# Performance work log

Measured on AMD Instinct MI355X. Metric: run time of the kernel, lower is better.

## Reference

```python
"""Hybrid decoder trunk: DEPTH layers, each one pre-RMSNorm mixer sub-layer with four parallel head groups.

Each layer: h = RMSNorm(x); ONE combined input projection h @ w_in whose columns are partitioned among
  A  Conformer convolution module (GLU -> causal depthwise conv width 31 -> group LayerNorm -> swish -> pointwise)
  B  sliding-window GQA (window 128) with learned per-head sinks, QK-norm and shared T5 relative bias, banded blocks
  C  Griffin RG-LRU (width-4 causal conv -> block-diagonal gates -> gated linear recurrence via associative scan)
  D  gated linear attention (GLA) with low-rank forget gate, chunked form
Every branch output is multiplied by its own SiLU gate path (Mamba-style widening), the four branch outputs are
concatenated (each 256 wide) and passed through ONE output projection, added to the residual stream.

Inputs: x (BATCH, SEQ, D_MODEL) float32 plus per-layer parameters stacked on a leading DEPTH axis,
and one T5 bias table (N_BUCKETS, B_HEADS) shared by all layers. Output: (BATCH, SEQ, D_MODEL).
"""
import math
import jax, jax.numpy as jnp
from jax import lax
import numpy as np

D_MODEL = 1024
BATCH = 4
SEQ = 4096
DEPTH = 4

D_MIX = D_MODEL
W_GROUP = D_MIX // 4
EPS = 1e-6
CONV_A_WIDTH = 31
A_GROUPS = 4
B_HEADS = 4
B_KV_HEADS = 2
B_HEAD_DIM = W_GROUP // B_HEADS
WINDOW = 128
BLOCK = 128
N_BUCKETS = 32
MAX_DISTANCE = 128
CONV_C_WIDTH = 4
C_BLOCKS = 4
C_BLOCK_DIM = W_GROUP // C_BLOCKS
LRU_C = 8.0
D_HEADS = 4
D_KEY_DIM = (W_GROUP // 2) // D_HEADS
D_VAL_DIM = W_GROUP // D_HEADS
GATE_RANK = 16
GATE_TAU = 16.0
CHUNK = 64

SPLIT_SIZES = [
    W_GROUP, W_GROUP, W_GROUP,
    B_HEADS * B_HEAD_DIM, B_KV_HEADS * B_HEAD_DIM, B_KV_HEADS * B_HEAD_DIM, W_GROUP,
    W_GROUP, W_GROUP,
    D_HEADS * D_KEY_DIM, D_HEADS * D_KEY_DIM, D_HEADS * D_VAL_DIM, GATE_RANK, W_GROUP,
]
IN_COLS = int(sum(SPLIT_SIZES))
SPLIT_POINTS = [int(v) for v in np.cumsum(SPLIT_SIZES)[:-1]]


def rmsnorm(x, g):
    xf = x.astype(jnp.float32)
    y = xf * lax.rsqrt(jnp.mean(xf * xf, axis=-1, keepdims=True) + EPS)
    return (y * g.astype(jnp.float32)).astype(x.dtype)


def causal_dwconv(x, w, b):
    k = w.shape[0]
    y = lax.conv_general_dilated(x, w[:, None, :].astype(x.dtype), window_strides=(1,),
                                 padding=[(k - 1, 0)], dimension_numbers=("NWC", "WIO", "NWC"),
                                 feature_group_count=x.shape[-1])
    return y + b.astype(x.dtype)


def conformer_conv(val, glu, w_dw, b_dw, ln_g, ln_b, w_pw):
    u = val * jax.nn.sigmoid(glu)
    u = causal_dwconv(u, w_dw, b_dw)
    bsz, t, c = u.shape
    ug = u.reshape(bsz, t, A_GROUPS, c // A_GROUPS).astype(jnp.float32)
    mu = jnp.mean(ug, axis=-1, keepdims=True)
    var = jnp.mean(jnp.square(ug - mu), axis=-1, keepdims=True)
    ug = ((ug - mu) * lax.rsqrt(var + EPS)).reshape(bsz, t, c)
    u = (ug * ln_g.astype(jnp.float32) + ln_b.astype(jnp.float32)).astype(val.dtype)
    return jax.nn.silu(u) @ w_pw


def t5_bucket(dist):
    max_exact = N_BUCKETS // 2
    d = jnp.maximum(dist, 1).astype(jnp.float32)
    large = max_exact + (jnp.log(d / max_exact) / math.log(MAX_DISTANCE / max_exact)
                         * (N_BUCKETS - max_exact)).astype(jnp.int32)
    large = jnp.minimum(large, N_BUCKETS - 1)
    return jnp.where(dist < max_exact, dist, large)


def swa_sink_attention(q, k, v, q_g, k_g, sinks, bias):
    bsz, t, _ = q.shape
    nb = t // BLOCK
    grp = B_HEADS // B_KV_HEADS
    q = rmsnorm(q.reshape(bsz, t, B_KV_HEADS, grp, B_HEAD_DIM), q_g)
    k = rmsnorm(k.reshape(bsz, t, B_KV_HEADS, B_HEAD_DIM), k_g)
    v = v.reshape(bsz, t, B_KV_HEADS, B_HEAD_DIM)
    qb = q.reshape(bsz, nb, BLOCK, B_KV_HEADS, grp, B_HEAD_DIM)

    def band(z):
        prev = jnp.pad(z, ((0, 0), (BLOCK, 0), (0, 0), (0, 0)))[:, :t]
        shp = (bsz, nb, BLOCK, B_KV_HEADS, B_HEAD_DIM)
        return jnp.concatenate([prev.reshape(shp), z.reshape(shp)], axis=2)

    kb, vb = band(k), band(v)
    s = jnp.einsum('bnqhgd,bnkhd->bnhgqk', qb, kb,
                   preferred_element_type=jnp.float32) * (B_HEAD_DIM ** -0.5)
    s = s + bias.reshape(B_KV_HEADS, grp, BLOCK, 2 * BLOCK).astype(jnp.float32)[None, None]
    qi = jnp.arange(BLOCK)[:, None]
    kj = jnp.arange(2 * BLOCK)[None, :]
    dist = qi + BLOCK - kj
    keypos = jnp.arange(nb)[:, None, None] * BLOCK - BLOCK + kj[None]
    valid = (dist >= 0)[None] & (dist < WINDOW)[None] & (keypos >= 0)
    s = jnp.where(valid[None, :, None, None], s, -jnp.inf)
    sink = sinks.reshape(B_KV_HEADS, grp).astype(jnp.float32)[None, None, :, :, None, None]
    m = jnp.maximum(jnp.max(s, axis=-1, keepdims=True), sink)
    p = jnp.exp(s - m)
    p = p / (jnp.sum(p, axis=-1, keepdims=True) + jnp.exp(sink - m))
    o = jnp.einsum('bnhgqk,bnkhd->bnqhgd', p.astype(v.dtype), vb)
    return o.reshape(bsz, t, B_HEADS * B_HEAD_DIM)


def rg_lru(xc, conv_w, conv_b, w_r, b_r, w_i, b_i, lam):
    x = causal_dwconv(xc, conv_w, conv_b)
    bsz, t, c = x.shape
    xb = x.reshape(bsz, t, C_BLOCKS, C_BLOCK_DIM)
    r = jax.nn.sigmoid(jnp.einsum('btnc,ncd->btnd', xb, w_r).reshape(bsz, t, c) + b_r)
    i = jax.nn.sigmoid(jnp.einsum('btnc,ncd->btnd', xb, w_i).reshape(bsz, t, c) + b_i)
    log_a = (-LRU_C * r.astype(jnp.float32)) * jax.nn.softplus(-lam.astype(jnp.float32))
    a = jnp.exp(log_a)
    u = jnp.sqrt(-jnp.expm1(2.0 * log_a)) * (i * x).astype(jnp.float32)

    def combine(left, right):
        a1, b1 = left
        a2, b2 = right
        return a1 * a2, a2 * b1 + b2

    _, h = lax.associative_scan(combine, (a, u), axis=1)
    return h.astype(x.dtype)


def gla(q, k, v, lr, w_up, b_up, norm_g):
    bsz, t, _ = q.shape
    nc = t // CHUNK
    f32 = jnp.float32
    g = jax.nn.log_sigmoid((lr @ w_up + b_up).astype(f32)) / GATE_TAU
    q = q.reshape(bsz, nc, CHUNK, D_HEADS, D_KEY_DIM).astype(f32) * (D_KEY_DIM ** -0.5)
    k = k.reshape(bsz, nc, CHUNK, D_HEADS, D_KEY_DIM).astype(f32)
    vv = v.reshape(bsz, nc, CHUNK, D_HEADS, D_VAL_DIM).astype(f32)
    g = g.reshape(bsz, nc, CHUNK, D_HEADS, D_KEY_DIM)
    b = jnp.cumsum(g, axis=2)
    b_last = b[:, :, -1:]
    q_t = q * jnp.exp(b)
    k_t = k * jnp.exp(-b)
    k_end = k * jnp.exp(b_last - b)
    causal = jnp.tril(jnp.ones((CHUNK, CHUNK), f32))
    att = jnp.einsum('bnihd,bnjhd->bnhij', q_t, k_t) * causal
    o_intra = jnp.einsum('bnhij,bnjhe->bnihe', att, vv)
    d_state = jnp.einsum('bnjhd,bnjhe->bnhde', k_end, vv)
    decay = jnp.exp(b_last[:, :, 0])

    def step(state, inp):
        ds, dec = inp
        return state * dec[..., None] + ds, state

    s0 = jnp.zeros((bsz, D_HEADS, D_KEY_DIM, D_VAL_DIM), f32)
    _, s_prev = lax.scan(step, s0, (jnp.moveaxis(d_state, 1, 0), jnp.moveaxis(decay, 1, 0)))
    s_prev = jnp.moveaxis(s_prev, 0, 1)
    o_inter = jnp.einsum('bnihd,bnhde->bnihe', q_t, s_prev)
    o = (o_intra + o_inter).reshape(bsz, t, D_HEADS, D_VAL_DIM)
    o = rmsnorm(o, norm_g)
    return o.reshape(bsz, t, D_HEADS * D_VAL_DIM).astype(v.dtype)


def setup_inputs(seed: int = 0) -> dict:
    key = jax.random.key(seed)
    ks = jax.random.split(key, 24)
    f32 = jnp.float32
    nrm = lambda k, shp, s: jax.random.normal(k, shp, f32) * s
    a0 = jax.random.uniform(ks[20], (DEPTH, W_GROUP), f32, 0.9, 0.999)
    base = a0 ** (1.0 / LRU_C)
    return {
        "x": jax.random.normal(ks[0], (BATCH, SEQ, D_MODEL), f32),
        "norm_g": 1.0 + nrm(ks[1], (DEPTH, D_MODEL), 0.02),
        "w_in": nrm(ks[2], (DEPTH, D_MODEL, IN_COLS), D_MODEL ** -0.5),
        "a_conv_w": nrm(ks[3], (DEPTH, CONV_A_WIDTH, W_GROUP), CONV_A_WIDTH ** -0.5),
        "a_conv_b": nrm(ks[4], (DEPTH, W_GROUP), 0.01),
        "a_ln_g": 1.0 + nrm(ks[5], (DEPTH, W_GROUP), 0.02),
        "a_ln_b": nrm(ks[6], (DEPTH, W_GROUP), 0.01),
        "a_pw": nrm(ks[7], (DEPTH, W_GROUP, W_GROUP), W_GROUP ** -0.5),
        "b_q_g": 1.0 + nrm(ks[8], (DEPTH, B_HEAD_DIM), 0.02),
        "b_k_g": 1.0 + nrm(ks[9], (DEPTH, B_HEAD_DIM), 0.02),
        "b_sinks": nrm(ks[10], (DEPTH, B_HEADS), 0.5),
        "rel_bias": nrm(ks[11], (N_BUCKETS, B_HEADS), 0.5),
        "c_conv_w": nrm(ks[12], (DEPTH, CONV_C_WIDTH, W_GROUP), CONV_C_WIDTH ** -0.5),
        "c_conv_b": nrm(ks[13], (DEPTH, W_GROUP), 0.01),
        "c_w_r": nrm(ks[14], (DEPTH, C_BLOCKS, C_BLOCK_DIM, C_BLOCK_DIM), C_BLOCK_DIM ** -0.5),
        "c_b_r": nrm(ks[15], (DEPTH, W_GROUP), 0.01),
        "c_w_i": nrm(ks[16], (DEPTH, C_BLOCKS, C_BLOCK_DIM, C_BLOCK_DIM), C_BLOCK_DIM ** -0.5),
        "c_b_i": nrm(ks[17], (DEPTH, W_GROUP), 0.01),
        "c_lambda": jnp.log(base) - jnp.log1p(-base),
        "d_w_up": nrm(ks[18], (DEPTH, GATE_RANK, D_HEADS * D_KEY_DIM), GATE_RANK ** -0.5),
        "d_b_up": nrm(ks[19], (DEPTH, D_HEADS * D_KEY_DIM), 0.01),
        "d_norm_g": 1.0 + nrm(ks[21], (DEPTH, D_VAL_DIM), 0.02),
        "w_out": nrm(ks[22], (DEPTH, D_MIX, D_MODEL), 0.5 * D_MIX ** -0.5),
    }


def reference(x, norm_g, w_in, a_conv_w, a_conv_b, a_ln_g, a_ln_b, a_pw, b_q_g, b_k_g, b_sinks,
              rel_bias, c_conv_w, c_conv_b, c_w_r, c_b_r, c_w_i, c_b_i, c_lambda, d_w_up, d_b_up,
              d_norm_g, w_out):
    dist = jnp.arange(BLOCK)[:, None] + BLOCK - jnp.arange(2 * BLOCK)[None, :]
    bucket = t5_bucket(jnp.clip(dist, 0, None))
    bias = jnp.transpose(rel_bias[bucket], (2, 0, 1))
    for l in range(DEPTH):
        h = rmsnorm(x, norm_g[l])
        proj = h @ w_in[l]
        (a_val, a_glu, a_gate, bq, bk, bv, b_gate, c_x, c_gate,
         dq, dk, dv, d_lr, d_gate) = jnp.split(proj, SPLIT_POINTS, axis=-1)
        ya = conformer_conv(a_val, a_glu, a_conv_w[l], a_conv_b[l], a_ln_g[l], a_ln_b[l], a_pw[l]) * jax.nn.silu(a_gate)
        yb = swa_sink_attention(bq, bk, bv, b_q_g[l], b_k_g[l], b_sinks[l], bias) * jax.nn.silu(b_gate)
        yc = rg_lru(c_x, c_conv_w[l], c_conv_b[l], c_w_r[l], c_b_r[l], c_w_i[l], c_b_i[l], c_lambda[l]) * jax.nn.silu(c_gate)
        yd = gla(dq, dk, dv, d_lr, d_w_up[l], d_b_up[l], d_norm_g[l]) * jax.nn.silu(d_gate)
        y = jnp.concatenate([ya, yb, yc, yd], axis=-1)
        x = x + y @ w_out[l]
    return x
```

## Files before the change

kernel.hip:

```cpp
#include <hip/hip_runtime.h>
#include <cstdio>
#include <cstdint>
template <int CTRL> __device__ __forceinline__ float dpp(float x) { return __builtin_bit_cast(float, __builtin_amdgcn_mov_dpp(__builtin_bit_cast(int, x), CTRL, 0xf, 0xf, true)); }
constexpr int DPP_XOR1 = 0xB1, DPP_XOR2 = 0x4E, DPP_XOR7 = 0x141, DPP_XOR8 = 0x128;
__device__ __forceinline__ float sum8(float v) { v += dpp<DPP_XOR1>(v); v += dpp<DPP_XOR2>(v); v += dpp<DPP_XOR7>(v); return v; }
__device__ __forceinline__ float sum16(float v) { v = sum8(v); v += dpp<DPP_XOR8>(v); return v; }
__device__ __forceinline__ float xsum16(float x) { auto s = __builtin_amdgcn_permlane16_swap(__float_as_uint(x), __float_as_uint(x), false, false); return __uint_as_float(s[0]) + __uint_as_float(s[1]); }
__device__ __forceinline__ float xsum32(float x) { auto s = __builtin_amdgcn_permlane32_swap(__float_as_uint(x), __float_as_uint(x), false, false); return __uint_as_float(s[0]) + __uint_as_float(s[1]); }
__device__ __forceinline__ float xmax32(float x) { auto s = __builtin_amdgcn_permlane32_swap(__float_as_uint(x), __float_as_uint(x), false, false); return fmaxf(__uint_as_float(s[0]), __uint_as_float(s[1])); }
__device__ __forceinline__ float xget32(float x, int hi) { auto s = __builtin_amdgcn_permlane32_swap(__float_as_uint(x), __float_as_uint(x), false, false); return __uint_as_float(hi ? s[0] : s[1]); }
__device__ __forceinline__ float sum32(float v) { return xsum16(sum16(v)); }
namespace pg8 {
#define PG8_LAS __attribute__((address_space(3)))
typedef unsigned short bf16_t;
typedef short bf16x8 __attribute__((ext_vector_type(8)));
typedef float f32x4 __attribute__((ext_vector_type(4)));
typedef unsigned u32x4 __attribute__((ext_vector_type(4)));
constexpr int BM = 256, BK = 64, HALF = 128, HTB = HALF * BK * 2  , STAGE_BYTES = 8 * HTB, NXCD = 8, WGM = 8;

__host__ __device__ __forceinline__ int lds_byte(int r, int c) { const int st = (r >> 4) * 2 + (c >> 5), rr = r & 15, cc = c & 31, ob = rr * 64 + cc * 2; return st * 1024 + (ob ^ (((ob >> 9) & 1) << 5)); }
__host__ __device__ __forceinline__ void stage_rc(int b, int& R, int& C) { const int st = b / 1024, sb = b % 1024, swz = sb ^ (((sb >> 9) & 1) << 5); R = (st >> 1) * 16 + swz / 64; C = (st & 1) * 32 + (swz % 64) / 2; }
__host__ __device__ __forceinline__ int perm32(int rho) { const int n = rho >> 4, i = rho & 15; return 8 * (i >> 2) + 4 * n + (i & 3); }

struct Unit { int pm, pn; };
// ... 460 lines not shown
#pragma unroll
          for (int j = 0; j < 8; ++j) { q[8 * ks + j] = t8[j]; ss = fmaf(t8[j], t8[j], ss); } }
      ss = xsum32(ss);
      const float rs = rsq(ss * (1.f / 64.f) + EPS) * 0.125f;
#pragma unroll
      for (int ks = 0; ks < 4; ++ks) { float t8[8];
#pragma unroll
          for (int j = 0; j < 8; ++j) t8[j] = q[8 * ks + j] * rs * b_q_g[l * 64 + 16 * ks + 8 * h + j];
          qf[ks] = as_frag(pack8(t8)); } }
    u32x2 gwB[2][4];
#pragma unroll
    for (int et = 0; et < 2; ++et)
#pragma unroll
        for (int g4 = 0; g4 < 4; ++g4) gwB[et][g4] = *(const u32x2*)(PROJ + tokq * NP + PC_BGATE + head * 64 + 32 * et + 8 * g4 + 4 * h);
    f32x16 S[5];
    { const f32x4* bt = (const f32x4*)(WSP(float, WS_BIAS)) + (size_t)head * 5 * 4 * 64 + lane;
#pragma unroll
      for (int kt = 0; kt < 5; ++kt)
#pragma unroll
          for (int q4 = 0; q4 < 4; ++q4) { const f32x4 v = bt[(kt * 4 + q4) * 64]; S[kt][4 * q4 + 0] = v.x; S[kt][4 * q4 + 1] = v.y; S[kt][4 * q4 + 2] = v.z; S[kt][4 * q4 + 3] = v.w; } }
    __syncthreads();
#pragma unroll
    for (int kt = 0; kt < 5; ++kt) { const int kb = 32 * (s + kt);
#pragma unroll
        for (int ks = 0; ks < 4; ++ks) { const bf16x8 a = *(const LAS bf16x8*)(lds + (kb + r) * 144 + (16 * ks + 8 * h) * 2); S[kt] = MFMA32(a, qf[ks], S[kt]); } }
    const float sink = b_sinks[l * 4 + head]; float mx = sink;
#pragma unroll
    for (int kt = 0; kt < 5; ++kt) { const bool dead = (t0 == 0) && (s + kt < 4);
#pragma unroll
        for (int rg = 0; rg < 16; ++rg) { const float v = dead ? -INFINITY : S[kt][rg]; S[kt][rg] = v; mx = fmaxf(mx, v); } }
    mx = xmax32(mx);
    float sum = 0.f;
#pragma unroll
    for (int kt = 0; kt < 5; ++kt)
#pragma unroll
        for (int rg = 0; rg < 16; ++rg) { const float p = fexp(S[kt][rg] - mx); S[kt][rg] = p; sum += p; }
    sum = xsum32(sum);
    const float inv = 1.0f / (sum + fexp(sink - mx));
    f32x16 O[2]; O[0] = (f32x16)(0.f); O[1] = (f32x16)(0.f);
#define B_PV(kt, SP) do { const bf16x8 pf = frag_acc<8 * SP>(S[kt]); const int kb = 32 * (s + kt) + 16 * SP + 4 * h; \
        _Pragma("unroll") for (int et = 0; et < 2; ++et) { const LAS unsigned char* vp = lds + B_VT_OFF + (32 * et + r) * B_VT_STRIDE + kb * 2; \
            const u32x2 lo = *(const LAS u32x2*)vp, hi = *(const LAS u32x2*)(vp + 16); O[et] = MFMA32(as_frag((u32x4){lo.x, lo.y, hi.x, hi.y}), pf, O[et]); } } while (0)
#pragma unroll
    for (int kt = 0; kt < 5; ++kt) { B_PV(kt, 0); B_PV(kt, 1); }
#undef B_PV
#pragma unroll
    for (int et = 0; et < 2; ++et)
#pragma unroll
        for (int g4 = 0; g4 < 4; ++g4) { const int d = 32 * et + 8 * g4 + 4 * h; const u32x2 gw = gwB[et][g4];
            u32x2 o; o.x = pk2(O[et][4 * g4 + 0] * inv * silu(bf_lo(gw.x)), O[et][4 * g4 + 1] * inv * silu(bf_hi(gw.x))); o.y = pk2(O[et][4 * g4 + 2] * inv * silu(bf_lo(gw.y)), O[et][4 * g4 + 3] * inv * silu(bf_hi(gw.y)));
            *(u32x2*)(Y + tokq * DM + 256 + head * 64 + d) = o; }
    __syncthreads();
}
constexpr int C_AA = 128 * 144, C_UU = C_AA + 64 * 129 * 4, C_SEG = C_UU + 64 * 129 * 4, C_CARRY = C_SEG + 4096, C_CST = C_CARRY + 512, C_LOOK = C_CST + 1024;
constexpr unsigned SPIN_CAP = 1u << 16;
__device__ __forceinline__ void gr_store(unsigned long long* g, unsigned tag, float v) { __hip_atomic_store(g, ((unsigned long long)tag << 32) | (unsigned long long)__float_as_uint(v), __ATOMIC_RELAXED, __HIP_MEMORY_SCOPE_AGENT); }
__device__ __forceinline__ unsigned long long gr_load(const unsigned long long* g) { return __hip_atomic_load(g, __ATOMIC_RELAXED, __HIP_MEMORY_SCOPE_AGENT); }
__device__ __forceinline__ void mixer_c(Frame& F, int l, int unit, unsigned* qh, unsigned& nxt) {
    CArgs* A = get_args(); const float* c_conv_w = A->in[I_C_CONV_W]; const float* c_conv_b = A->in[I_C_CONV_B]; const float* c_b_r = A->in[I_C_B_R]; const float* c_b_i = A->in[I_C_B_I]; const float* c_lambda = A->in[I_C_LAMBDA]; bf16_t* WrT = WSP(bf16_t, WS_WR); bf16_t* WiT = WSP(bf16_t, WS_WI); bf16_t* Y = WSP(bf16_t, WS_Y); bf16_t* PROJ = WSP(bf16_t, WS_PROJ);
    unsigned long long* GC = WSP(unsigned long long, WS_GC);
    LAS unsigned char* lds = F.lds; const int tid = F.tid, lane = F.lane, w = F.wave;
    const int tile = unit >> 4, b = (unit >> 2) & 3, n = unit & 3, t0 = tile * 128; const unsigned tag = (unsigned)l + 1u;
    LAS float* Aa = (LAS float*)(lds + C_AA); LAS float* Uu = (LAS float*)(lds + C_UU); LAS float* SegX = (LAS float*)(lds + C_SEG); LAS float* Carry = (LAS float*)(lds + C_CARRY); LAS float* Cst = (LAS float*)(lds + C_CST); LAS float* LookY = (LAS float*)(lds + C_LOOK);
    const int pc = tid & 7, trow = tid >> 3;
    const int tt = w & 3, mt = w >> 2, r = lane & 31, h = lane >> 5;
    const int sc = tid & 63, seg = tid >> 6;
    u32x4 gwC[2];
#pragma unroll
    for (int it = 0; it < 2; ++it) gwC[it] = *(const u32x4*)(PROJ + ((size_t)b * SEQ + t0 + trow + 64 * it) * NP + PC_CGATE + 64 * n + 8 * pc);
    if (tid < 64) { const int cg = l * 256 + 64 * n + tid;
        Cst[4 * tid + 0] = c_b_r[cg]; Cst[4 * tid + 1] = c_b_i[cg]; Cst[4 * tid + 2] = -8.0f * log1pf(expf(-c_lambda[cg])); Cst[4 * tid + 3] = 0.f; }
    { float cw[4][8], cb[8];
#pragma unroll
      for (int j = 0; j < 8; ++j) { cb[j] = c_conv_b[l * 256 + 64 * n + 8 * pc + j];
#pragma unroll
          for (int jj = 0; jj < 4; ++jj) cw[jj][j] = c_conv_w[((size_t)l * 4 + jj) * 256 + 64 * n + 8 * pc + j]; }
#pragma unroll
      for (int it = 0; it < 2; ++it) { const int t = trow + 64 * it, tok = t0 + t; float acc[8];
#pragma unroll
          for (int j = 0; j < 8; ++j) acc[j] = cb[j];
#pragma unroll
          for (int jj = 0; jj < 4; ++jj) { const int tk = tok - 3 + jj, tkc = tk < 0 ? 0 : tk;
              const u32x4 wv = *(const u32x4*)(PROJ + ((size_t)b * SEQ + tkc) * NP + PC_CX + 64 * n + 8 * pc); float x8[8]; unpack8(wv, x8); const float m = tk < 0 ? 0.f : 1.f;
#pragma unroll
              for (int j = 0; j < 8; ++j) acc[j] = fmaf(cw[jj][j] * m, x8[j], acc[j]); }
          *(LAS u32x4*)(lds + t * 144 + pc * 16) = pack8(acc); } }
    __syncthreads();
    { bf16x8 wrf[4], wif[4];
#pragma unroll
      for (int ks = 0; ks < 4; ++ks) { const size_t o = ((size_t)(l * 4 + n) * 64 + 32 * mt + r) * 64 + 16 * ks + 8 * h; wrf[ks] = *(const bf16x8*)(WrT + o); wif[ks] = *(const bf16x8*)(WiT + o); }
      f32x16 R = (f32x16)(0.f), I = (f32x16)(0.f);
#pragma unroll
      for (int ks = 0; ks < 4; ++ks) { const bf16x8 bfr = *(const LAS bf16x8*)(lds + (32 * tt + r) * 144 + (16 * ks + 8 * h) * 2); R = MFMA32(wrf[ks], bfr, R); I = MFMA32(wif[ks], bfr, I); }
      const int t = 32 * tt + r;
#pragma unroll
      for (int g4 = 0; g4 < 4; ++g4) { const int c0 = 32 * mt + 8 * g4 + 4 * h; const u32x2 xw = *(const LAS u32x2*)(lds + t * 144 + c0 * 2);
          const float xc[4] = {bf_lo(xw.x), bf_hi(xw.x), bf_lo(xw.y), bf_hi(xw.y)};
#pragma unroll
          for (int j = 0; j < 4; ++j) { const f32x4 cs = *(const LAS f32x4*)(Cst + 4 * (c0 + j));
              const float rr = sigm(R[4 * g4 + j] + cs.x), ii = sigm(I[4 * g4 + j] + cs.y), la = cs.z * rr, a = fexp(la), u = __builtin_amdgcn_sqrtf(fmaxf(one_minus_exp(2.0f * la), 0.f)) * (ii * xc[j]);
              Aa[(c0 + j) * 129 + t] = a; Uu[(c0 + j) * 129 + t] = u; }
          __builtin_amdgcn_sched_barrier(0); } }
    __syncthreads();
    float a[16], u[16];
    { float Ap = 1.f, Hp = 0.f;
#pragma unroll
      for (int i = 0; i < 16; ++i) { a[i] = Aa[sc * 129 + 16 * seg + i]; u[i] = Uu[sc * 129 + 16 * seg + i]; }
#pragma unroll
      for (int i = 0; i < 16; ++i) { Hp = fmaf(a[i], Hp, u[i]); Ap *= a[i]; }
      SegX[(seg * 64 + sc) * 2] = Ap; SegX[(seg * 64 + sc) * 2 + 1] = Hp; }
    __syncthreads();
    { unsigned long long* gbase = GC + ((size_t)((b * 4 + n) * 32) * 128) + 2 * lane;
      if (w == 0) { float At = 1.f, Ht = 0.f;
#pragma unroll
          for (int s2 = 0; s2 < 8; ++s2) { const float As = SegX[(s2 * 64 + lane) * 2], Hs = SegX[(s2 * 64 + lane) * 2 + 1]; Ht = fmaf(As, Ht, Hs); At *= As; }
          gr_store(gbase + (size_t)tile * 128, tag, At); gr_store(gbase + (size_t)tile * 128 + 1, tag, Ht); }
      float Aw = 1.f, Hw = 0.f; const int p0 = 4 * w;
      if (p0 < tile) { unsigned long long ga[4], gh[4]; unsigned spins = 0;
          for (;;) { bool ok = true;
#pragma unroll
              for (int k = 0; k < 4; ++k) { const int p = (p0 + k < tile) ? p0 + k : tile - 1; ga[k] = gr_load(gbase + (size_t)p * 128); gh[k] = gr_load(gbase + (size_t)p * 128 + 1);
                  ok = ok && ((unsigned)(ga[k] >> 32) == tag) && ((unsigned)(gh[k] >> 32) == tag); }
              if (__all(ok) || ++spins > SPIN_CAP) break;
              __builtin_amdgcn_s_sleep(2); }
#pragma unroll
          for (int k = 0; k < 4; ++k) if (p0 + k < tile) { const float Ap = __uint_as_float((unsigned)ga[k]), Hp = __uint_as_float((unsigned)gh[k]); Hw = fmaf(Ap, Hw, Hp); Aw *= Ap; } }
      LookY[(w * 64 + lane) * 2] = Aw; LookY[(w * 64 + lane) * 2 + 1] = Hw; }
    __syncthreads();
    if (tid == 0) nxt = __hip_atomic_fetch_add(qh, 1u, __ATOMIC_RELAXED, __HIP_MEMORY_SCOPE_AGENT);
    { float hh = 0.f;
#pragma unroll
      for (int w2 = 0; w2 < 8; ++w2) hh = fmaf(LookY[(w2 * 64 + sc) * 2], hh, LookY[(w2 * 64 + sc) * 2 + 1]);
      for (int s2 = 0; s2 < seg; ++s2) hh = fmaf(SegX[(s2 * 64 + sc) * 2], hh, SegX[(s2 * 64 + sc) * 2 + 1]);
#pragma unroll
      for (int i = 0; i < 16; ++i) { hh = fmaf(a[i], hh, u[i]); Uu[sc * 129 + 16 * seg + i] = hh; } }
    __syncthreads();
#pragma unroll
    for (int it = 0; it < 2; ++it) { const int t = trow + 64 * it; const size_t tokg = (size_t)b * SEQ + t0 + t;
        float g8[8], y8[8]; unpack8(gwC[it], g8);
#pragma unroll
        for (int j = 0; j < 8; ++j) y8[j] = Uu[(8 * pc + j) * 129 + t] * silu(g8[j]);
        *(u32x4*)(Y + tokg * DM + 512 + 64 * n + 8 * pc) = pack8(y8); }
    __syncthreads();
}

typedef short s16x4 __attribute__((ext_vector_type(4)));
__device__ __forceinline__ u32x2 tr_read4(const LAS unsigned char* p) { const s16x4 v = __builtin_amdgcn_ds_read_tr16_b64_v4i16((LAS s16x4*)p); return __builtin_bit_cast(u32x2, v); }

constexpr int D_WAVE = 14464, D_VT = 5120, D_DEC = 14336, D_SST = 8 * D_WAVE, D_SIN = D_SST  , D_PDL = D_SST + 8192;
static_assert(D_PDL + 128 <= RING_BYTES, "mixer D LDS map");
constexpr int GD_STRIDE = 2112;
__device__ __forceinline__ void mixer_d(Frame& F, int l, int unit) {
    CArgs* A = get_args(); const float* d_w_up = A->in[I_D_W_UP]; const float* d_b_up = A->in[I_D_B_UP]; const float* d_norm_g = A->in[I_D_NORM_G]; bf16_t* Y = WSP(bf16_t, WS_Y); bf16_t* PROJ = WSP(bf16_t, WS_PROJ);
    unsigned long long* GD = WSP(unsigned long long, WS_GD);
    const int tid = F.tid, lane = F.lane, w = F.wave;
    const int grp = unit >> 4, b = (unit >> 2) & 3, head = unit & 3, r = lane & 31, h = lane >> 5; const unsigned tag = (unsigned)l + 1u;
    LAS unsigned char* scr = F.lds + w * D_WAVE; LAS unsigned char* VT = scr + D_VT; LAS float* Dec = (LAS float*)(scr + D_DEC); LAS f32x4* Sst = (LAS f32x4*)(F.lds + D_SST); LAS f32x4* Sin = (LAS f32x4*)(F.lds + D_SIN); LAS float* Pdl = (LAS float*)(F.lds + D_PDL);
    bf16x8 wupf; { float t8[8];
#pragma unroll
        for (int j = 0; j < 8; ++j) t8[j] = d_w_up[((size_t)l * 16 + 8 * h + j) * 128 + 32 * head + r];
        wupf = as_frag(pack8(t8)); }
    const float bup = d_b_up[l * 128 + 32 * head + r];
    Sst[tid] = (f32x4){0.f, 0.f, 0.f, 0.f}; if (tid < 32) Pdl[tid] = 1.f;
    __syncthreads();
    const int chunk = 8 * grp + w; const size_t mrow0 = (size_t)b * SEQ + 64 * chunk;
    float qv[32], kv[32], bb[32];
    f32x16 G[2];
#pragma unroll
    for (int tile = 0; tile < 2; ++tile) { const bf16x8 lrf = *(const bf16x8*)(PROJ + (mrow0 + 32 * tile + r) * NP + PC_DLR + 8 * h); G[tile] = MFMA32(lrf, wupf, (f32x16)(0.f)); }
    { const bf16_t* qbase = PROJ + mrow0 * NP + PC_DQ + 32 * head; const unsigned loff = (unsigned)(4 * h * NP + r);
#pragma unroll
      for (int i = 0; i < 32; ++i) { const unsigned o = loff + (unsigned)((32 * (i >> 4) + 8 * ((i >> 2) & 3) + (i & 3)) * NP);
          qv[i] = __uint_as_float((unsigned)qbase[o] << 16); kv[i] = __uint_as_float((unsigned)qbase[o + (PC_DK - PC_DQ)] << 16); } }
    float run = 0.f;
#pragma unroll
    for (int k = 0; k < 8; ++k) { float c[4];
#pragma unroll
        for (int j = 0; j < 4; ++j) { const float z = G[k >> 2][4 * (k & 3) + j] + bup; const float gl = -(fmaxf(-z, 0.f) + log1p_01(fexp(-fabsf(z)))) * (1.f / 16.f); c[j] = (j ? c[j - 1] : 0.f) + gl; }
        const float tot = c[3], ptot = xget32(tot, h); const float pre = run + (h ? ptot : 0.f);
#pragma unroll
        for (int j = 0; j < 4; ++j) bb[4 * k + j] = pre + c[j];
        run += tot + ptot; }
    const float blast = run, dec = fexp(blast);
    if (h == 0) Dec[r] = dec;
#pragma unroll
    for (int i = 0; i < 32; ++i) { const int t = 32 * (i >> 4) + 8 * ((i >> 2) & 3) + 4 * h + (i & 3); *(LAS bf16_t*)(scr + t * 80 + r * 2) = (bf16_t)f2bf(qv[i] * 0.17677669529663687f * fexp(bb[i])); }
    __builtin_amdgcn_wave_barrier(); asm volatile("" ::: "memory");
    bf16x8 qB[2][2], qP[2][2];
#pragma unroll
    for (int it = 0; it < 2; ++it)
#pragma unroll
        for (int ks = 0; ks < 2; ++ks) { const LAS unsigned char* p = scr + (32 * it + r) * 80; qB[it][ks] = *(const LAS bf16x8*)(p + (16 * ks + 8 * h) * 2);
            const u32x2 lo = *(const LAS u32x2*)(p + (16 * ks + 4 * h) * 2), hi = *(const LAS u32x2*)(p + (16 * ks + 8 + 4 * h) * 2); qP[it][ks] = as_frag((u32x4){lo.x, lo.y, hi.x, hi.y}); }
    __builtin_amdgcn_wave_barrier(); asm volatile("" ::: "memory");
#pragma unroll
// ... 52 lines not shown
      f32x4 sin = (f32x4){0.f, 0.f, 0.f, 0.f}; const int d0 = 8 * ((tid >> 6) & 3) + 4 * ((tid >> 5) & 1);
      const unsigned long long* gb = GD + (size_t)((b * 4 + head) * 8) * GD_STRIDE;
      for (int p0 = 0; p0 < grp; p0 += 4) { unsigned long long gs[4][4], gd[4][4]; unsigned spins = 0;
          for (;;) { bool ok = true;
#pragma unroll
              for (int k = 0; k < 4; ++k) { const int p = (p0 + k < grp) ? p0 + k : grp - 1; const unsigned long long* gp = gb + (size_t)p * GD_STRIDE;
#pragma unroll
                  for (int e = 0; e < 4; ++e) { gs[k][e] = gr_load(gp + 4 * tid + e); gd[k][e] = gr_load(gp + 2048 + d0 + e); ok = ok && ((unsigned)(gs[k][e] >> 32) == tag) && ((unsigned)(gd[k][e] >> 32) == tag); } }
              if (__all(ok) || ++spins > SPIN_CAP) break;
              __builtin_amdgcn_s_sleep(2); }
#pragma unroll
          for (int k = 0; k < 4; ++k) if (p0 + k < grp) {
              sin.x = fmaf(sin.x, __uint_as_float((unsigned)gd[k][0]), __uint_as_float((unsigned)gs[k][0])); sin.y = fmaf(sin.y, __uint_as_float((unsigned)gd[k][1]), __uint_as_float((unsigned)gs[k][1]));
              sin.z = fmaf(sin.z, __uint_as_float((unsigned)gd[k][2]), __uint_as_float((unsigned)gs[k][2])); sin.w = fmaf(sin.w, __uint_as_float((unsigned)gd[k][3]), __uint_as_float((unsigned)gs[k][3])); } }
      Sin[tid] = sin; }
    __syncthreads();
    bf16x8 SA[2][2];
#pragma unroll
    for (int et = 0; et < 2; ++et) {
#pragma unroll
        for (int q4 = 0; q4 < 4; ++q4) { const f32x4 v = Sin[(et * 4 + q4) * 64 + lane]; L[et][4 * q4 + 0] = fmaf(pdv[4 * q4 + 0], v.x, L[et][4 * q4 + 0]); L[et][4 * q4 + 1] = fmaf(pdv[4 * q4 + 1], v.y, L[et][4 * q4 + 1]);
            L[et][4 * q4 + 2] = fmaf(pdv[4 * q4 + 2], v.z, L[et][4 * q4 + 2]); L[et][4 * q4 + 3] = fmaf(pdv[4 * q4 + 3], v.w, L[et][4 * q4 + 3]); }
        SA[et][0] = frag_acc<0>(L[et]); SA[et][1] = frag_acc<8>(L[et]); }
#pragma unroll
    for (int it = 0; it < 2; ++it) { f32x16 o[2]; o[0] = (f32x16)(0.f); o[1] = (f32x16)(0.f);
#pragma unroll
        for (int jt = 0; jt <= it; ++jt) { const int idx = (jt == 0) ? it : 2;
#pragma unroll
            for (int sp = 0; sp < 2; ++sp)
#pragma unroll
                for (int et = 0; et < 2; ++et) { const LAS unsigned char* vp = vrb + (32 * jt + 16 * sp + 4 * h) * 144 + 64 * et; const u32x2 lo = tr_read4(vp), hi = tr_read4(vp + 8 * 144);
                    o[et] = MFMA32(as_frag((u32x4){lo.x, lo.y, hi.x, hi.y}), P[idx][sp], o[et]); } }
#pragma unroll
        for (int ks = 0; ks < 2; ++ks)
#pragma unroll
            for (int et = 0; et < 2; ++et) o[et] = MFMA32(SA[et][ks], qP[it][ks], o[et]);
        float ss = 0.f;
#pragma unroll
        for (int et = 0; et < 2; ++et)
#pragma unroll
            for (int rg = 0; rg < 16; ++rg) ss = fmaf(o[et][rg], o[et][rg], ss);
        ss = xsum32(ss);
        const float rstd = rsq(ss * (1.f / 64.f) + EPS); const size_t tok = mrow0 + 32 * it + r;
#pragma unroll
        for (int et = 0; et < 2; ++et)
#pragma unroll
            for (int g4 = 0; g4 < 4; ++g4) { const int e = 32 * et + 8 * g4 + 4 * h; const f32x4 ng = *(const f32x4*)(d_norm_g + l * 64 + e); const u32x2 gw = *(const u32x2*)(PROJ + tok * NP + PC_DGATE + 64 * head + e);
                u32x2 ov; ov.x = pk2(o[et][4 * g4 + 0] * rstd * ng.x * silu(bf_lo(gw.x)), o[et][4 * g4 + 1] * rstd * ng.y * silu(bf_hi(gw.x)));
                ov.y = pk2(o[et][4 * g4 + 2] * rstd * ng.z * silu(bf_lo(gw.y)), o[et][4 * g4 + 3] * rstd * ng.w * silu(bf_hi(gw.y)));
                *(u32x2*)(Y + tok * DM + 768 + 64 * head + e) = ov; } }
    __syncthreads();
}

constexpr int U_D = 128, U_C = 512, U_B = 256, U_A = 256, U_MIX = U_C + U_D + U_B + U_A, U_W = (I_L + NWAVES - 1) / NWAVES;
__global__ void __launch_bounds__(NTHR, 2) fwd_kernel(Args args) {
    extern __shared__ __attribute__((aligned(16))) unsigned char lds_raw[];
    Frame F;
    F.lds = (LAS unsigned char*)lds_raw; F.MISC = (volatile LAS unsigned*)(F.lds + MISC_OFF);
    F.tid = threadIdx.x; F.lane = F.tid & 63; F.wave = __builtin_amdgcn_readfirstlane(F.tid >> 6); F.G = gridDim.x;
    for (int u = F.tid; u < 256; u += NTHR) ((LAS unsigned*)(F.lds + LDSCTL_OFF))[u] = 0u;
    __syncthreads();
    XcdBarrier bar = xcd_barrier_post((unsigned*)(args.ws + WS_CTL) + CW_BAR, F.MISC + 8);
#define GRID_BAR() xcd_barrier(bar)
    p0_prologue(F);
    GRID_BAR();
#pragma unroll 1
    for (int l = 0; l < DEPTH; ++l) {
        { CArgs* A = get_args();
          pg8::Gemm g{WSP(bf16_t, WS_XB), WSP(bf16_t, WS_WIN) + (size_t)l * NP * DM, M, NP, DM}; pg8::StaticOrder S; S.init(M, NP, F.G, (int)blockIdx.x);
          pg8::EpiProj E{WSP(bf16_t, WS_PROJ), NP, WSP(float, WS_SSQ), __builtin_amdgcn_make_buffer_rsrc(WSP(bf16_t, WS_PROJ), 0, (int)((size_t)M * NP * 2), 0x00020000)};
          pg8::gemm_phase<pg8::EpiProj, pg8::StaticOrder, true, true>(F.lds, g, S, E); }
        int all_seen = 1;
        if (F.G == 256) { all_seen = 0;
            asm volatile("s_waitcnt vmcnt(0)" ::: "memory"); __syncthreads();
            if (F.tid == 0) { const int c = (int)blockIdx.x; unsigned* ctl = (unsigned*)(args.ws + WS_CTL);
                __hip_atomic_fetch_add(ctl + CW_PCNT + 64 * (l * 64 + 8 * (c & 7) + ((c >> 3) & 7)), 1u, RLX_AGENT); __hip_atomic_fetch_add(ctl + CW_GDONE + 64 * l, 1u, RLX_AGENT); }
        } else GRID_BAR();
        { CArgs* A = get_args(); unsigned* qh = WSP(unsigned, WS_CTL) + CW_Q + 64 * l;
          __syncthreads();
          if (F.tid == 0) F.MISC[16] = __hip_atomic_fetch_add(qh, 1u, RLX_AGENT);
          __syncthreads();
          int u = (int)F.MISC[16];
          const int U_TOTAL = U_MIX + (l + 1 < DEPTH ? U_W : 0);
          while (u < U_TOTAL) {
              const bool pre = u >= U_D + U_C;
              unsigned nxt = 0u; if (pre && F.tid == 0) nxt = __hip_atomic_fetch_add(qh, 1u, RLX_AGENT);
              if (!all_seen) {
                  if (F.tid == 0) { int need = 1, bb = 0, lo = 0, hi = 0;
                      if (u < U_D) { bb = (u >> 2) & 3; lo = 512 * (u >> 4); hi = lo + 511; }
                      else if (u < U_C + U_D) { const int uc = u - U_D; bb = (uc >> 2) & 3; lo = 128 * (uc >> 4) - 3; hi = lo + 130; }
                      else if (u < U_C + U_D + U_A) { const int ua = u - U_C - U_D; bb = ua >> 6; lo = 64 * (ua & 63) - 30; hi = lo + 93; }
                      else if (u < U_MIX) { const int ub = u - U_C - U_D - U_A; bb = ub >> 6; lo = 128 * ((ub >> 1) & 31) - 128; hi = lo + 255; }
                      else need = 0;
                      unsigned* ctl = (unsigned*)(A->ws + WS_CTL); unsigned* pc = ctl + CW_PCNT + 64 * (l * 64 + 16 * bb);
                      const int p0 = (lo < 0 ? 0 : lo) >> 8, p1 = hi >> 8; unsigned sp = 0;
                      if (need) while ((__hip_atomic_load(pc + 64 * p0, RLX_AGENT) < 4u || __hip_atomic_load(pc + 64 * p1, RLX_AGENT) < 4u) && ++sp < (1u << 20)) __builtin_amdgcn_s_sleep(1);
                      const unsigned gd = __hip_atomic_load(ctl + CW_GDONE + 64 * l, RLX_AGENT);
                      __builtin_amdgcn_fence(__ATOMIC_ACQUIRE, "agent"); asm volatile("s_waitcnt vmcnt(0)" ::: "memory");
                      F.MISC[18] = (gd >= (unsigned)F.G) ? 1u : 0u; }
                  __syncthreads();
                  all_seen = (int)F.MISC[18];
              }
              Frame FL = F; { int t = F.tid; asm volatile("" : "+v"(t)); FL.tid = t; FL.lane = t & 63; FL.wave = __builtin_amdgcn_readfirstlane(t >> 6); }
              if (u < U_D) { mixer_d(FL, l, u); }
              else if (u < U_C + U_D) { mixer_c(FL, l, u - U_D, qh, nxt); }
              else if (u < U_C + U_D + U_A) { mixer_a(FL, l, u - U_C - U_D); }
              else if (u < U_MIX) { mixer_b(FL, l, u - U_C - U_D - U_A); }
              else { const int it = (u - U_MIX) * NWAVES + FL.wave; if (it < I_L) convert_item(FL, l + 1, it); __syncthreads(); }
              if (F.tid == 0) F.MISC[16] = (pre || (u >= U_D && u < U_D + U_C)) ? nxt : __hip_atomic_fetch_add(qh, 1u, RLX_AGENT);
              __syncthreads();
              u = (int)F.MISC[16];
          }
        }
        GRID_BAR();
        { CArgs* A = get_args();
          pg8::Gemm g{WSP(bf16_t, WS_Y), WSP(bf16_t, WS_WOUT) + (size_t)l * DM * DM, M, DM, DM}; pg8::StaticOrder S; S.init(M, DM, F.G, (int)blockIdx.x);
          pg8::EpiRes E{A->in[I_X], A->out, WSP(bf16_t, WS_XB), WSP(float, WS_SSQ), l == 0 ? 0 : (l + 1 < DEPTH ? 1 : 2), __builtin_amdgcn_make_buffer_rsrc(WSP(bf16_t, WS_XB), 0, (int)((size_t)M * DM * 2), 0x00020000)};
          pg8::gemm_phase<pg8::EpiRes, pg8::StaticOrder, true, true>(F.lds, g, S, E); }
        if (l + 1 < DEPTH) {
            if (F.G == 256) {
                asm volatile("s_waitcnt vmcnt(0)" ::: "memory"); __syncthreads();
                if (F.tid == 0) { unsigned* cnt = (unsigned*)(args.ws + WS_CTL) + CW_TEAM + 64 * (l * 64 + ((int)blockIdx.x & 63));
                    __hip_atomic_fetch_add(cnt, 1u, RLX_AGENT);
                    unsigned sp = 0; while (__hip_atomic_load(cnt, RLX_AGENT) < 4u && ++sp < (1u << 20)) __builtin_amdgcn_s_sleep(1);
                    __builtin_amdgcn_fence(__ATOMIC_ACQUIRE, "agent"); asm volatile("s_waitcnt vmcnt(0)" ::: "memory"); }
                __syncthreads();
            } else GRID_BAR();
        }
    }
}

extern "C" void kernel_launch(void* const* d_in, const int* in_sizes, int n_in, void* d_out, int out_size, void* d_ws, size_t ws_size, hipStream_t stream) {
    static int grid = 0;
    if (grid == 0) {
        if (n_in != 23 || in_sizes[0] != M * DM || out_size != M * DM || ws_size < WS_END) { fprintf(stderr, "kernel_launch: unexpected problem shape (n_in %d, in0 %d, out %d, ws %zu)\n", n_in, n_in > 0 ? in_sizes[0] : -1, out_size, ws_size); grid = -1; return; }
        int dev = 0, cus = 0, per_cu = 0;
        if (hipGetDevice(&dev) != hipSuccess || hipDeviceGetAttribute(&cus, hipDeviceAttributeMultiprocessorCount, dev) != hipSuccess) { grid = -1; return; }
        if (hipFuncSetAttribute((const void*)fwd_kernel, hipFuncAttributeMaxDynamicSharedMemorySize, LDS_BYTES) != hipSuccess) { fprintf(stderr, "kernel_launch: hipFuncSetAttribute failed\n"); grid = -1; return; }
        if (hipOccupancyMaxActiveBlocksPerMultiprocessor(&per_cu, (const void*)fwd_kernel, NTHR, LDS_BYTES) != hipSuccess || per_cu < 1) { fprintf(stderr, "kernel_launch: occupancy query says %d blocks per CU\n", per_cu); grid = -1; (void)hipGetLastError(); return; }
        grid = cus * per_cu < 256 ? cus * per_cu : 256;
    }
    if (grid <= 0) return;
    (void)hipMemsetAsync((char*)d_ws + WS_CTL, 0, CTL_ZERO_BYTES, stream);
// ... 8 lines not shown
```

Before: 840.8 us.

## Process two sequence tiles per RG-LRU work unit to halve unit count

Each RG-LRU (mixer C) work unit now covers two consecutive 128-token tiles instead of one, halving the number of C units. All conv inputs for both tiles are prefetched into registers up front, and gate weights are loaded once. The second tile's carry-in comes from the first tile's final state held in LDS, so the cross-unit lookback only waits on earlier pairs. This cuts per-unit queue, dependency-wait and lookback overhead. In exchange it raises register pressure, doubles segment LDS, and lengthens the serial dependency chain inside each unit.

```diff
diff --git a/kernel.hip b/kernel.hip
--- a/kernel.hip
+++ b/kernel.hip
@@ -536,7 +536,7 @@
             *(u32x2*)(Y + tokq * DM + 256 + head * 64 + d) = o; }
     __syncthreads();
 }
-constexpr int C_AA = 128 * 144, C_UU = C_AA + 64 * 129 * 4, C_SEG = C_UU + 64 * 129 * 4, C_CARRY = C_SEG + 4096, C_CST = C_CARRY + 512, C_LOOK = C_CST + 1024;
+constexpr int C_AA = 128 * 144, C_UU = C_AA + 64 * 129 * 4, C_SEG = C_UU + 64 * 129 * 4, C_CARRY = C_SEG + 8192, C_CST = C_CARRY + 512, C_LOOK = C_CST + 1024;
 constexpr unsigned SPIN_CAP = 1u << 16;
 __device__ __forceinline__ void gr_store(unsigned long long* g, unsigned tag, float v) { __hip_atomic_store(g, ((unsigned long long)tag << 32) | (unsigned long long)__float_as_uint(v), __ATOMIC_RELAXED, __HIP_MEMORY_SCOPE_AGENT); }
 __device__ __forceinline__ unsigned long long gr_load(const unsigned long long* g) { return __hip_atomic_load(g, __ATOMIC_RELAXED, __HIP_MEMORY_SCOPE_AGENT); }
@@ -544,62 +544,68 @@
     CArgs* A = get_args(); const float* c_conv_w = A->in[I_C_CONV_W]; const float* c_conv_b = A->in[I_C_CONV_B]; const float* c_b_r = A->in[I_C_B_R]; const float* c_b_i = A->in[I_C_B_I]; const float* c_lambda = A->in[I_C_LAMBDA]; bf16_t* WrT = WSP(bf16_t, WS_WR); bf16_t* WiT = WSP(bf16_t, WS_WI); bf16_t* Y = WSP(bf16_t, WS_Y); bf16_t* PROJ = WSP(bf16_t, WS_PROJ);
     unsigned long long* GC = WSP(unsigned long long, WS_GC);
     LAS unsigned char* lds = F.lds; const int tid = F.tid, lane = F.lane, w = F.wave;
-    const int tile = unit >> 4, b = (unit >> 2) & 3, n = unit & 3, t0 = tile * 128; const unsigned tag = (unsigned)l + 1u;
+    const int pair = unit >> 4, b = (unit >> 2) & 3, n = unit & 3; const unsigned tag = (unsigned)l + 1u;
     LAS float* Aa = (LAS float*)(lds + C_AA); LAS float* Uu = (LAS float*)(lds + C_UU); LAS float* SegX = (LAS float*)(lds + C_SEG); LAS float* Carry = (LAS float*)(lds + C_CARRY); LAS float* Cst = (LAS float*)(lds + C_CST); LAS float* LookY = (LAS float*)(lds + C_LOOK);
     const int pc = tid & 7, trow = tid >> 3;
     const int tt = w & 3, mt = w >> 2, r = lane & 31, h = lane >> 5;
     const int sc = tid & 63, seg = tid >> 6;
-    u32x4 gwC[2];
-#pragma unroll
-    for (int it = 0; it < 2; ++it) gwC[it] = *(const u32x4*)(PROJ + ((size_t)b * SEQ + t0 + trow + 64 * it) * NP + PC_CGATE + 64 * n + 8 * pc);
+    u32x4 xin[2][2][4];
+#pragma unroll
+    for (int hf = 0; hf < 2; ++hf)
+#pragma unroll
+        for (int it = 0; it < 2; ++it) { const int tok = 128 * (2 * pair + hf) + trow + 64 * it; const bf16_t* rp = PROJ + (size_t)b * SEQ * NP + 64 * n + 8 * pc;
+#pragma unroll
+            for (int jj = 0; jj < 4; ++jj) { const int tk = tok - 3 + jj, tkc = tk < 0 ? 0 : tk; xin[hf][it][jj] = *(const u32x4*)(rp + (size_t)tkc * NP + PC_CX); } }
     if (tid < 64) { const int cg = l * 256 + 64 * n + tid;
         Cst[4 * tid + 0] = c_b_r[cg]; Cst[4 * tid + 1] = c_b_i[cg]; Cst[4 * tid + 2] = -8.0f * log1pf(expf(-c_lambda[cg])); Cst[4 * tid + 3] = 0.f; }
-    { float cw[4][8], cb[8];
-#pragma unroll
-      for (int j = 0; j < 8; ++j) { cb[j] = c_conv_b[l * 256 + 64 * n + 8 * pc + j];
-#pragma unroll
-          for (int jj = 0; jj < 4; ++jj) cw[jj][j] = c_conv_w[((size_t)l * 4 + jj) * 256 + 64 * n + 8 * pc + j]; }
-#pragma unroll
-      for (int it = 0; it < 2; ++it) { const int t = trow + 64 * it, tok = t0 + t; float acc[8];
-#pragma unroll
-          for (int j = 0; j < 8; ++j) acc[j] = cb[j];
-#pragma unroll
-          for (int jj = 0; jj < 4; ++jj) { const int tk = tok - 3 + jj, tkc = tk < 0 ? 0 : tk;
-              const u32x4 wv = *(const u32x4*)(PROJ + ((size_t)b * SEQ + tkc) * NP + PC_CX + 64 * n + 8 * pc); float x8[8]; unpack8(wv, x8); const float m = tk < 0 ? 0.f : 1.f;
-#pragma unroll
-              for (int j = 0; j < 8; ++j) acc[j] = fmaf(cw[jj][j] * m, x8[j], acc[j]); }
-          *(LAS u32x4*)(lds + t * 144 + pc * 16) = pack8(acc); } }
-    __syncthreads();
-    { bf16x8 wrf[4], wif[4];
-#pragma unroll
-      for (int ks = 0; ks < 4; ++ks) { const size_t o = ((size_t)(l * 4 + n) * 64 + 32 * mt + r) * 64 + 16 * ks + 8 * h; wrf[ks] = *(const bf16x8*)(WrT + o); wif[ks] = *(const bf16x8*)(WiT + o); }
-      f32x16 R = (f32x16)(0.f), I = (f32x16)(0.f);
-#pragma unroll
-      for (int ks = 0; ks < 4; ++ks) { const bf16x8 bfr = *(const LAS bf16x8*)(lds + (32 * tt + r) * 144 + (16 * ks + 8 * h) * 2); R = MFMA32(wrf[ks], bfr, R); I = MFMA32(wif[ks], bfr, I); }
-      const int t = 32 * tt + r;
-#pragma unroll
-      for (int g4 = 0; g4 < 4; ++g4) { const int c0 = 32 * mt + 8 * g4 + 4 * h; const u32x2 xw = *(const LAS u32x2*)(lds + t * 144 + c0 * 2);
-          const float xc[4] = {bf_lo(xw.x), bf_hi(xw.x), bf_lo(xw.y), bf_hi(xw.y)};
-#pragma unroll
-          for (int j = 0; j < 4; ++j) { const f32x4 cs = *(const LAS f32x4*)(Cst + 4 * (c0 + j));
-              const float rr = sigm(R[4 * g4 + j] + cs.x), ii = sigm(I[4 * g4 + j] + cs.y), la = cs.z * rr, a = fexp(la), u = __builtin_amdgcn_sqrtf(fmaxf(one_minus_exp(2.0f * la), 0.f)) * (ii * xc[j]);
-              Aa[(c0 + j) * 129 + t] = a; Uu[(c0 + j) * 129 + t] = u; }
-          __builtin_amdgcn_sched_barrier(0); } }
-    __syncthreads();
-    float a[16], u[16];
-    { float Ap = 1.f, Hp = 0.f;
-#pragma unroll
-      for (int i = 0; i < 16; ++i) { a[i] = Aa[sc * 129 + 16 * seg + i]; u[i] = Uu[sc * 129 + 16 * seg + i]; }
-#pragma unroll
-      for (int i = 0; i < 16; ++i) { Hp = fmaf(a[i], Hp, u[i]); Ap *= a[i]; }
-      SegX[(seg * 64 + sc) * 2] = Ap; SegX[(seg * 64 + sc) * 2 + 1] = Hp; }
-    __syncthreads();
-    { unsigned long long* gbase = GC + ((size_t)((b * 4 + n) * 32) * 128) + 2 * lane;
-      if (w == 0) { float At = 1.f, Ht = 0.f;
-#pragma unroll
-          for (int s2 = 0; s2 < 8; ++s2) { const float As = SegX[(s2 * 64 + lane) * 2], Hs = SegX[(s2 * 64 + lane) * 2 + 1]; Ht = fmaf(As, Ht, Hs); At *= As; }
-          gr_store(gbase + (size_t)tile * 128, tag, At); gr_store(gbase + (size_t)tile * 128 + 1, tag, Ht); }
-      float Aw = 1.f, Hw = 0.f; const int p0 = 4 * w;
+    bf16x8 wrf[4], wif[4];
+#pragma unroll
+    for (int ks = 0; ks < 4; ++ks) { const size_t o = ((size_t)(l * 4 + n) * 64 + 32 * mt + r) * 64 + 16 * ks + 8 * h; wrf[ks] = *(const bf16x8*)(WrT + o); wif[ks] = *(const bf16x8*)(WiT + o); }
+    unsigned long long* gbase = GC + ((size_t)((b * 4 + n) * 32) * 128) + 2 * lane;
+    float a[2][16], u[2][16];
+#pragma unroll
+    for (int hf = 0; hf < 2; ++hf) { const int tile = 2 * pair + hf, t0 = tile * 128; LAS float* Seg = SegX + 1024 * hf;
+        float cw[4][8], cb[8];
+#pragma unroll
+        for (int j = 0; j < 8; ++j) { cb[j] = c_conv_b[l * 256 + 64 * n + 8 * pc + j];
+#pragma unroll
+            for (int jj = 0; jj < 4; ++jj) cw[jj][j] = c_conv_w[((size_t)l * 4 + jj) * 256 + 64 * n + 8 * pc + j]; }
+#pragma unroll
+        for (int it = 0; it < 2; ++it) { const int t = trow + 64 * it, tok = t0 + t; float acc[8];
+#pragma unroll
+            for (int j = 0; j < 8; ++j) acc[j] = cb[j];
+#pragma unroll
+            for (int jj = 0; jj < 4; ++jj) { float x8[8]; unpack8(xin[hf][it][jj], x8); const float m = (tok - 3 + jj) < 0 ? 0.f : 1.f;
+#pragma unroll
+                for (int j = 0; j < 8; ++j) acc[j] = fmaf(cw[jj][j] * m, x8[j], acc[j]); }
+            *(LAS u32x4*)(lds + t * 144 + pc * 16) = pack8(acc); }
+        __syncthreads();
+        { f32x16 R = (f32x16)(0.f), I = (f32x16)(0.f);
+#pragma unroll
+          for (int ks = 0; ks < 4; ++ks) { const bf16x8 bfr = *(const LAS bf16x8*)(lds + (32 * tt + r) * 144 + (16 * ks + 8 * h) * 2); R = MFMA32(wrf[ks], bfr, R); I = MFMA32(wif[ks], bfr, I); }
+          const int t = 32 * tt + r;
+#pragma unroll
+          for (int g4 = 0; g4 < 4; ++g4) { const int c0 = 32 * mt + 8 * g4 + 4 * h; const u32x2 xw = *(const LAS u32x2*)(lds + t * 144 + c0 * 2);
+              const float xc[4] = {bf_lo(xw.x), bf_hi(xw.x), bf_lo(xw.y), bf_hi(xw.y)};
+#pragma unroll
+              for (int j = 0; j < 4; ++j) { const f32x4 cs = *(const LAS f32x4*)(Cst + 4 * (c0 + j));
+                  const float rr = sigm(R[4 * g4 + j] + cs.x), ii = sigm(I[4 * g4 + j] + cs.y), la = cs.z * rr, av = fexp(la), uv = __builtin_amdgcn_sqrtf(fmaxf(one_minus_exp(2.0f * la), 0.f)) * (ii * xc[j]);
+                  Aa[(c0 + j) * 129 + t] = av; Uu[(c0 + j) * 129 + t] = uv; }
+              __builtin_amdgcn_sched_barrier(0); } }
+        __syncthreads();
+        { float Ap = 1.f, Hp = 0.f;
+#pragma unroll
+          for (int i = 0; i < 16; ++i) { a[hf][i] = Aa[sc * 129 + 16 * seg + i]; u[hf][i] = Uu[sc * 129 + 16 * seg + i]; }
+#pragma unroll
+          for (int i = 0; i < 16; ++i) { Hp = fmaf(a[hf][i], Hp, u[hf][i]); Ap *= a[hf][i]; }
+          Seg[(seg * 64 + sc) * 2] = Ap; Seg[(seg * 64 + sc) * 2 + 1] = Hp; }
+        __syncthreads();
+        if (w == 0) { float At = 1.f, Ht = 0.f;
+#pragma unroll
+            for (int s2 = 0; s2 < 8; ++s2) { const float As = Seg[(s2 * 64 + lane) * 2], Hs = Seg[(s2 * 64 + lane) * 2 + 1]; Ht = fmaf(As, Ht, Hs); At *= As; }
+            gr_store(gbase + (size_t)tile * 128, tag, At); gr_store(gbase + (size_t)tile * 128 + 1, tag, Ht); }
+    }
+    { const int tile = 2 * pair; float Aw = 1.f, Hw = 0.f; const int p0 = 4 * w;
       if (p0 < tile) { unsigned long long ga[4], gh[4]; unsigned spins = 0;
           for (;;) { bool ok = true;
 #pragma unroll
@@ -612,19 +618,29 @@
       LookY[(w * 64 + lane) * 2] = Aw; LookY[(w * 64 + lane) * 2 + 1] = Hw; }
     __syncthreads();
     if (tid == 0) nxt = __hip_atomic_fetch_add(qh, 1u, __ATOMIC_RELAXED, __HIP_MEMORY_SCOPE_AGENT);
-    { float hh = 0.f;
-#pragma unroll
-      for (int w2 = 0; w2 < 8; ++w2) hh = fmaf(LookY[(w2 * 64 + sc) * 2], hh, LookY[(w2 * 64 + sc) * 2 + 1]);
-      for (int s2 = 0; s2 < seg; ++s2) hh = fmaf(SegX[(s2 * 64 + sc) * 2], hh, SegX[(s2 * 64 + sc) * 2 + 1]);
-#pragma unroll
-      for (int i = 0; i < 16; ++i) { hh = fmaf(a[i], hh, u[i]); Uu[sc * 129 + 16 * seg + i] = hh; } }
-    __syncthreads();
-#pragma unroll
-    for (int it = 0; it < 2; ++it) { const int t = trow + 64 * it; const size_t tokg = (size_t)b * SEQ + t0 + t;
-        float g8[8], y8[8]; unpack8(gwC[it], g8);
-#pragma unroll
-        for (int j = 0; j < 8; ++j) y8[j] = Uu[(8 * pc + j) * 129 + t] * silu(g8[j]);
-        *(u32x4*)(Y + tokg * DM + 512 + 64 * n + 8 * pc) = pack8(y8); }
+#pragma unroll
+    for (int hf = 0; hf < 2; ++hf) { const int t0 = (2 * pair + hf) * 128; const LAS float* Seg = SegX + 1024 * hf;
+        u32x4 gwC[2];
+#pragma unroll
+        for (int it = 0; it < 2; ++it) gwC[it] = *(const u32x4*)(PROJ + ((size_t)b * SEQ + t0 + trow + 64 * it) * NP + PC_CGATE + 64 * n + 8 * pc);
+        { float hh = 0.f;
+          if (hf == 0) {
+#pragma unroll
+              for (int w2 = 0; w2 < 8; ++w2) hh = fmaf(LookY[(w2 * 64 + sc) * 2], hh, LookY[(w2 * 64 + sc) * 2 + 1]);
+          } else hh = Carry[sc];
+          for (int s2 = 0; s2 < seg; ++s2) hh = fmaf(Seg[(s2 * 64 + sc) * 2], hh, Seg[(s2 * 64 + sc) * 2 + 1]);
+#pragma unroll
+          for (int i = 0; i < 16; ++i) { hh = fmaf(a[hf][i], hh, u[hf][i]); Uu[sc * 129 + 16 * seg + i] = hh; }
+          if (hf == 0 && seg == 7) Carry[sc] = hh; }
+        __syncthreads();
+#pragma unroll
+        for (int it = 0; it < 2; ++it) { const int t = trow + 64 * it; const size_t tokg = (size_t)b * SEQ + t0 + t;
+            float g8[8], y8[8]; unpack8(gwC[it], g8);
+#pragma unroll
+            for (int j = 0; j < 8; ++j) y8[j] = Uu[(8 * pc + j) * 129 + t] * silu(g8[j]);
+            *(u32x4*)(Y + tokg * DM + 512 + 64 * n + 8 * pc) = pack8(y8); }
+        if (hf == 0) __syncthreads();
+    }
     __syncthreads();
 }
 
@@ -783,7 +799,7 @@
     __syncthreads();
 }
 
-constexpr int U_D = 128, U_C = 512, U_B = 256, U_A = 256, U_MIX = U_C + U_D + U_B + U_A, U_W = (I_L + NWAVES - 1) / NWAVES;
+constexpr int U_D = 128, U_C = 256, U_B = 256, U_A = 256, U_MIX = U_C + U_D + U_B + U_A, U_W = (I_L + NWAVES - 1) / NWAVES;
 __global__ void __launch_bounds__(NTHR, 2) fwd_kernel(Args args) {
     extern __shared__ __attribute__((aligned(16))) unsigned char lds_raw[];
     Frame F;
@@ -819,7 +835,7 @@
               if (!all_seen) {
                   if (F.tid == 0) { int need = 1, bb = 0, lo = 0, hi = 0;
                       if (u < U_D) { bb = (u >> 2) & 3; lo = 512 * (u >> 4); hi = lo + 511; }
-                      else if (u < U_C + U_D) { const int uc = u - U_D; bb = (uc >> 2) & 3; lo = 128 * (uc >> 4) - 3; hi = lo + 130; }
+                      else if (u < U_C + U_D) { const int uc = u - U_D; bb = (uc >> 2) & 3; lo = 256 * (uc >> 4) - 3; hi = lo + 258; }
                       else if (u < U_C + U_D + U_A) { const int ua = u - U_C - U_D; bb = ua >> 6; lo = 64 * (ua & 63) - 30; hi = lo + 93; }
                       else if (u < U_MIX) { const int ub = u - U_C - U_D - U_A; bb = ub >> 6; lo = 128 * ((ub >> 1) & 31) - 128; hi = lo + 255; }
                       else need = 0;
```

New measurement: 835.9 us. About the same (-0.6%).
